# Optimization experiments

Measured on AMD Instinct MI355X. Metric: run time of the kernel, lower is better.

Reference implementation:

```python
import math, functools
import jax, jax.numpy as jnp
from jax import lax


D_MODEL = 1024
BATCH = 8
SEQ = 2048
DEPTH = 1
DEC_BATCH = 128
DEC_SEQ = 1

N_META = 16
D_MIX = D_MODEL
HG_WIDTH = D_MIX // 2
HG_HEAD_DIM = 128
HG_HEADS = HG_WIDTH // HG_HEAD_DIM
HG_CHUNK = 64
SSM_WIDTH = D_MIX - HG_WIDTH
SSM_HEAD_DIM = 64
SSM_HEADS = SSM_WIDTH // SSM_HEAD_DIM
SSM_GROUPS = 2
SSM_STATE = 128
SSM_CHUNK = 128
CONV_WIDTH = 4
CONV_DIM = SSM_WIDTH + 2 * SSM_GROUPS * SSM_STATE
D_FF = 2816
D_IN_PROJ = 4 * HG_WIDTH + SSM_WIDTH + CONV_DIM + SSM_HEADS
SPLITS = (HG_WIDTH, 2 * HG_WIDTH, 3 * HG_WIDTH, 4 * HG_WIDTH,
          4 * HG_WIDTH + SSM_WIDTH, 4 * HG_WIDTH + SSM_WIDTH + CONV_DIM)
EPS = 1e-6


def rmsnorm(x, w):
    xf = x.astype(jnp.float32)
    y = xf * lax.rsqrt(jnp.mean(xf * xf, axis=-1, keepdims=True) + EPS)
    return (y * w.astype(jnp.float32)).astype(x.dtype)


def swiglu(x, wg, wu, wd):
    return (jax.nn.silu(x @ wg) * (x @ wu)) @ wd


def forget_lower_bound(lb_logits, layer):
    return jnp.cumsum(jax.nn.softmax(lb_logits.astype(jnp.float32), axis=0), axis=0)[layer]


def hgrn2_chunked(q, k, v, logf, s0, chunk):
    bsz, seqlen, nh, _ = q.shape
    dv = v.shape[-1]
    n = seqlen // chunk

    def to_chunks(t):
        return jnp.moveaxis(t.reshape((bsz, n, chunk) + t.shape[2:]), 1, 0)

    causal = jnp.tril(jnp.ones((chunk, chunk), dtype=bool))[None, :, :, None, None]

    def step(s, inp):
        qc, kc, vc, lc = inp
        b = jnp.cumsum(lc, axis=1)
        decay = jnp.exp(jnp.where(causal, b[:, :, None] - b[:, None, :], -jnp.inf))
        scores = jnp.einsum('bthk,bshk,btshk->bhts', qc, kc, decay)
        o = (jnp.einsum('bhts,bshv->bthv', scores, vc)
             + jnp.einsum('bthk,bhkv->bthv', qc * jnp.exp(b), s))
        b_last = b[:, -1]
        s = (s * jnp.exp(b_last)[..., None]
             + jnp.einsum('bshk,bshv->bhkv', kc * jnp.exp(b_last[:, None] - b), vc))
        return s, o

    s, o = lax.scan(step, s0, (to_chunks(q), to_chunks(k), to_chunks(v), to_chunks(logf)))
    return jnp.moveaxis(o, 0, 1).reshape(bsz, seqlen, nh, dv), s


def ssd_chunked(x, dt, bm, cm, h0, chunk, a_neg):
    bsz, seqlen, nh, hp = x.shape
    ng, ns = bm.shape[2], bm.shape[3]
    rep = nh // ng
    n = seqlen // chunk

    def to_chunks(t):
        return jnp.moveaxis(t.reshape((bsz, n, chunk) + t.shape[2:]), 1, 0)

    causal = jnp.tril(jnp.ones((chunk, chunk), dtype=bool))
    a_g = a_neg.reshape(ng, rep)

    def step(h, inp):
        xc, dtc, bc, cc = inp
        cum = jnp.cumsum(dtc * a_g, axis=1)
        cum_t = jnp.moveaxis(cum, 1, -1)
        seg = jnp.exp(jnp.where(causal, cum_t[..., :, None] - cum_t[..., None, :], -jnp.inf))
        cb = jnp.einsum('btgn,bsgn->bgts', cc, bc)
        y = jnp.einsum('bgts,bgrts,bsgr,bsgrp->btgrp', cb, seg, dtc, xc)
        y = y + jnp.einsum('btgn,bgrpn,btgr->btgrp', cc, h, jnp.exp(cum))
        last = cum[:, -1]
        h = (h * jnp.exp(last)[..., None, None]
             + jnp.einsum('bsgn,bsgr,bsgrp->bgrpn', bc, dtc * jnp.exp(last[:, None] - cum), xc))
        return h, y

    xg = x.reshape(bsz, seqlen, ng, rep, hp)
    dtg = dt.reshape(bsz, seqlen, ng, rep)
    h, y = lax.scan(step, h0.reshape(bsz, ng, rep, hp, ns),
                    (to_chunks(xg), to_chunks(dtg), to_chunks(bm), to_chunks(cm)))
    return jnp.moveaxis(y, 0, 1).reshape(bsz, seqlen, nh, hp), h.reshape(bsz, nh, hp, ns)


def run_segments(scan_fn, chunk, segs, state, *seqs):
    outs = []
    off = 0
    for n in segs:
        o, state = scan_fn(*[s[:, off:off + n] for s in seqs], state, math.gcd(n, chunk))
        outs.append(o)
        off += n
    return jnp.concatenate(outs, axis=1), state


def causal_conv(xbc, buf, w, b):
    xp = jnp.concatenate([buf, xbc], axis=1)
    seqlen = xbc.shape[1]
    out = b + xp[:, 0:seqlen] * w[0]
    for j in range(1, CONV_WIDTH):
        out = out + xp[:, j:j + seqlen] * w[j]
    return jax.nn.silu(out), xp[:, xp.shape[1] - (CONV_WIDTH - 1):]


def decoder_layer(h, segs, s_hg, s_ssm, s_conv, lb, n1, w1g, w1u, w1d, nm, w_in, hg_norm,
                  conv_w, conv_b, dt_bias, a_log, d_skip, ssm_norm, w_out, n2, w2g, w2u, w2d):
    f32 = jnp.float32
    bsz, seqlen, _ = h.shape
    h = h + 0.5 * swiglu(rmsnorm(h, n1), w1g, w1u, w1d)
    u = rmsnorm(h, nm) @ w_in
    q, fz, iv, g, z, xbc, dt_raw = jnp.split(u, SPLITS, axis=-1)

    fz = fz.astype(f32)
    logf = jnp.log(lb + (1.0 - lb) * jax.nn.sigmoid(fz))
    kk = (1.0 - lb) * jax.nn.sigmoid(-fz)
    hg_shape = (bsz, seqlen, HG_HEADS, HG_HEAD_DIM)
    o_hg, s_hg = run_segments(hgrn2_chunked, HG_CHUNK, segs, s_hg.astype(f32),
                              jax.nn.silu(q.astype(f32)).reshape(hg_shape), kk.reshape(hg_shape),
                              iv.astype(f32).reshape(hg_shape), logf.reshape(hg_shape))
    o_hg = o_hg * lax.rsqrt(jnp.mean(o_hg * o_hg, axis=-1, keepdims=True) + EPS)
    o_hg = o_hg.reshape(bsz, seqlen, HG_WIDTH) * hg_norm.astype(f32) * jax.nn.silu(g.astype(f32))

    xbc_act, conv_buf = causal_conv(xbc.astype(f32), s_conv.astype(f32), conv_w.astype(f32), conv_b.astype(f32))
    xs, bm, cm = jnp.split(xbc_act, (SSM_WIDTH, SSM_WIDTH + SSM_GROUPS * SSM_STATE), axis=-1)
    xs = xs.reshape(bsz, seqlen, SSM_HEADS, SSM_HEAD_DIM)
    bm = bm.reshape(bsz, seqlen, SSM_GROUPS, SSM_STATE)
    cm = cm.reshape(bsz, seqlen, SSM_GROUPS, SSM_STATE)
    dt = jax.nn.softplus(dt_raw.astype(f32) + dt_bias.astype(f32))
    a_neg = -jnp.exp(a_log.astype(f32))
    y, s_ssm = run_segments(functools.partial(ssd_chunked, a_neg=a_neg), SSM_CHUNK, segs,
                            s_ssm.astype(f32), xs, dt, bm, cm)
    y = y + d_skip.astype(f32)[:, None] * xs
    yz = (y.reshape(bsz, seqlen, SSM_WIDTH) * jax.nn.silu(z.astype(f32))).reshape(bsz, seqlen, SSM_GROUPS, -1)
    yz = yz * lax.rsqrt(jnp.mean(yz * yz, axis=-1, keepdims=True) + EPS)
    yz = yz.reshape(bsz, seqlen, SSM_WIDTH) * ssm_norm.astype(f32)

    mix = jnp.concatenate([o_hg, yz], axis=-1).astype(h.dtype) @ w_out
    h = h + mix
    h = h + 0.5 * swiglu(rmsnorm(h, n2), w2g, w2u, w2d)
    return h, s_hg, s_ssm, conv_buf


def setup_inputs(seed: int = 0) -> dict:
    key = jax.random.key(seed)
    ks = jax.random.split(key, 32)
    f32 = jnp.float32

    def nrm(k, shape, scale):
        return scale * jax.random.normal(k, shape, f32)

    L = DEPTH
    dt0 = jnp.exp(jax.random.uniform(ks[20], (L, SSM_HEADS), f32, math.log(1e-3), math.log(1e-1)))
    return {
        'x_prompt': nrm(ks[0], (BATCH, SEQ, D_MODEL), 1.0),
        'x_sample': nrm(ks[1], (DEC_BATCH, DEC_SEQ, D_MODEL), 1.0),
        'state_hgrn': nrm(ks[2], (L, DEC_BATCH, HG_HEADS, HG_HEAD_DIM, HG_HEAD_DIM), 0.3),
        'state_ssm': nrm(ks[3], (L, DEC_BATCH, SSM_HEADS, SSM_HEAD_DIM, SSM_STATE), 0.1),
        'state_conv': nrm(ks[4], (L, DEC_BATCH, CONV_WIDTH - 1, CONV_DIM), 1.0),
        'meta_tokens': nrm(ks[5], (N_META, D_MODEL), 1.0),
        'lb_logits': nrm(ks[6], (L + 1, HG_WIDTH), 0.5),
        'norm_ffn1': 1.0 + nrm(ks[7], (L, D_MODEL), 0.02),
        'w_ffn1_gate': nrm(ks[8], (L, D_MODEL, D_FF), D_MODEL ** -0.5),
        'w_ffn1_up': nrm(ks[9], (L, D_MODEL, D_FF), D_MODEL ** -0.5),
        'w_ffn1_down': nrm(ks[10], (L, D_FF, D_MODEL), D_FF ** -0.5),
        'norm_mix': 1.0 + nrm(ks[11], (L, D_MODEL), 0.02),
        'w_in': nrm(ks[12], (L, D_MODEL, D_IN_PROJ), D_MODEL ** -0.5),
        'hg_norm': 1.0 + nrm(ks[13], (L, HG_WIDTH), 0.02),
        'conv_w': nrm(ks[14], (L, CONV_WIDTH, CONV_DIM), CONV_WIDTH ** -0.5),
        'conv_b': nrm(ks[15], (L, CONV_DIM), 0.01),
        'dt_bias': dt0 + jnp.log(-jnp.expm1(-dt0)),
        'a_log': jnp.log(jax.random.uniform(ks[21], (L, SSM_HEADS), f32, 1.0, 16.0)),
        'd_skip': 1.0 + nrm(ks[16], (L, SSM_HEADS), 0.1),
        'ssm_norm': 1.0 + nrm(ks[17], (L, SSM_WIDTH), 0.02),
        'w_out': nrm(ks[18], (L, D_MIX, D_MODEL), D_MIX ** -0.5),
        'norm_ffn2': 1.0 + nrm(ks[19], (L, D_MODEL), 0.02),
        'w_ffn2_gate': nrm(ks[22], (L, D_MODEL, D_FF), D_MODEL ** -0.5),
        'w_ffn2_up': nrm(ks[23], (L, D_MODEL, D_FF), D_MODEL ** -0.5),
        'w_ffn2_down': nrm(ks[24], (L, D_FF, D_MODEL), D_FF ** -0.5),
        'norm_final': 1.0 + nrm(ks[25], (D_MODEL,), 0.02),
    }


def reference(x_prompt, x_sample, state_hgrn, state_ssm, state_conv, meta_tokens, lb_logits,
              norm_ffn1, w_ffn1_gate, w_ffn1_up, w_ffn1_down, norm_mix, w_in, hg_norm, conv_w, conv_b,
              dt_bias, a_log, d_skip, ssm_norm, w_out, norm_ffn2, w_ffn2_gate, w_ffn2_up, w_ffn2_down,
              norm_final):
    f32 = jnp.float32
    bp, seq_p, _ = x_prompt.shape
    seq_s = x_sample.shape[1]
    meta = jnp.broadcast_to(meta_tokens.astype(x_prompt.dtype)[None], (bp, N_META, D_MODEL))
    hp = jnp.concatenate([meta, x_prompt], axis=1)
    hs = x_sample
    hg_p, ssm_p, conv_p, hg_s, ssm_s, conv_s = [], [], [], [], [], []
    for l in range(DEPTH):
        lb = forget_lower_bound(lb_logits, l)
        w = (norm_ffn1[l], w_ffn1_gate[l], w_ffn1_up[l], w_ffn1_down[l], norm_mix[l], w_in[l], hg_norm[l],
             conv_w[l], conv_b[l], dt_bias[l], a_log[l], d_skip[l], ssm_norm[l], w_out[l],
             norm_ffn2[l], w_ffn2_gate[l], w_ffn2_up[l], w_ffn2_down[l])
        hp, a, b, c = decoder_layer(
            hp, (N_META, seq_p),
            jnp.zeros((bp, HG_HEADS, HG_HEAD_DIM, HG_HEAD_DIM), f32),
            jnp.zeros((bp, SSM_HEADS, SSM_HEAD_DIM, SSM_STATE), f32),
            jnp.zeros((bp, CONV_WIDTH - 1, CONV_DIM), f32),
            lb, *w)
        hg_p.append(a)
        ssm_p.append(b)
        conv_p.append(c)
        hs, a, b, c = decoder_layer(hs, (seq_s,), state_hgrn[l], state_ssm[l], state_conv[l], lb, *w)
        hg_s.append(a)
        ssm_s.append(b)
        conv_s.append(c)
    y_prompt = rmsnorm(hp[:, N_META:], norm_final)
    y_sample = rmsnorm(hs, norm_final)
    dt_out = x_prompt.dtype
    hgrn_prompt = jnp.stack(hg_p).astype(dt_out)
    ssm_prompt = jnp.stack(ssm_p).astype(dt_out)
    conv_prompt = jnp.stack(conv_p).astype(dt_out)
    hgrn_sample = jnp.stack(hg_s).astype(dt_out)
    ssm_sample = jnp.stack(ssm_s).astype(dt_out)
    conv_sample = jnp.stack(conv_s).astype(dt_out)
    return (y_prompt, y_sample, hgrn_prompt, ssm_prompt, conv_prompt, hgrn_sample, ssm_sample, conv_sample)
```

## Files before the change

### kernel.hip

```cpp
#include <hip/hip_runtime.h>
#include <cstdio>
#include <cstdint>
namespace pg8 {
#define PG8_LAS __attribute__((address_space(3)))
typedef unsigned short bf16_t;
typedef short bf16x8 __attribute__((ext_vector_type(8)));
typedef float f32x4 __attribute__((ext_vector_type(4)));
typedef unsigned u32x4 __attribute__((ext_vector_type(4)));
constexpr int BM = 256, BK = 64, HALF = 128, HTB = HALF * BK * 2  , STAGE_BYTES = 8 * HTB, NXCD = 8, WGM = 8;

__host__ __device__ __forceinline__ int lds_byte(int r, int c) { const int st = (r >> 4) * 2 + (c >> 5), rr = r & 15, cc = c & 31, ob = rr * 64 + cc * 2; return st * 1024 + (ob ^ (((ob >> 9) & 1) << 5)); }
__host__ __device__ __forceinline__ void stage_rc(int b, int& R, int& C) { const int st = b / 1024, sb = b % 1024, swz = sb ^ (((sb >> 9) & 1) << 5); R = (st >> 1) * 16 + swz / 64; C = (st & 1) * 32 + (swz % 64) / 2; }
__host__ __device__ __forceinline__ int perm32(int rho) { const int n = rho >> 4, i = rho & 15; return 8 * (i >> 2) + 4 * n + (i & 3); }

struct Unit { int pm, pn, k0, nt, kind, slot; };
struct Gemm { const bf16_t* A; const bf16_t* Bt; int M, N, K, lda; };

struct MixOrder {
    int nM, nN, nwg, G, c, ppu, npieces, rounds, wgm;
    __host__ __device__ __forceinline__ void init(int nM_, int N, int K, int G_, int c_, int split, int wgm_) { wgm = wgm_; nM = nM_; nN = N / BM; nwg = nM * nN; G = G_; c = c_; ppu = K / (2 * BK); npieces = split ? nN * ppu : 0; rounds = (nwg + G - 1) / G; }
    __host__ __device__ __forceinline__ bool next(int i, Unit& u) const {
        if (i >= rounds) { const int p = (i - rounds) * G + c; if (p >= npieces) return false; u.pm = nM; u.pn = p / ppu; u.k0 = 2 * (p % ppu); u.nt = 2; u.kind = 1; u.slot = p; return true; }
        const long L = (long)i * G + c; if (L >= nwg) return false;
        int wgid = (int)L; { const int q = nwg / NXCD, r = nwg % NXCD, xcd = wgid % NXCD, off = wgid / NXCD; wgid = (xcd < r ? xcd * (q + 1) : r * (q + 1) + (xcd - r) * q) + off; }
// ... 22 lines not shown
        float rs8[8];
#pragma unroll
        for (int i = 0; i < 8; ++i) rs8[i] = RSTD[row0 + (i >> 2) * HALF + (i & 3) * 16];
#pragma unroll
        for (int ai = 0; ai < 2; ++ai)
#pragma unroll
            for (int m = 0; m < 4; ++m) {
                const int row = row0 + ai * HALF + m * 16;
                const float rs = rs8[ai * 4 + m];
                float h[8];
#pragma unroll
                for (int n = 0; n < 2; ++n)
#pragma unroll
                    for (int j = 0; j < 4; ++j) { const float g = acc[ai][0][m][n][j] * rs, up = acc[ai][1][m][n][j] * rs; h[n * 4 + j] = silu_f(g) * up; }
                u32x4 w; w.x = cvt_pk_bf16(h[0], h[1]); w.y = cvt_pk_bf16(h[2], h[3]); w.z = cvt_pk_bf16(h[4], h[5]); w.w = cvt_pk_bf16(h[6], h[7]);
                if (ldh) *(u32x4*)(H + (size_t)row * ldh + col0) = w;
                else *(u32x4*)(H + ((size_t)((row >> 8) * nkt + (col0 >> 6)) * 256 + (row & 255)) * 64 + (col0 & 63)) = w;
            }
    }
};

struct EpiResid {
    static constexpr bool PERM = false, AFTER_DRAIN = false;
    const float* R0; float* D0;
    const float* RX; float* DX;
    bf16_t* HB; float* SS; float scale; unsigned long long* gran;
    __device__ __forceinline__ void operator()(const f32x4 (&acc)[2][2][4][2], const Unit& u, int wr, int wc, int fr, int fq) const {
        const float* rb = u.pm < 64 ? R0 + (size_t)u.pm * BM * 1024 : RX;
        float* db = u.pm < 64 ? D0 + (size_t)u.pm * BM * 1024 : DX;
        const int col0 = u.pn * BM + wc * 32 + 4 * fq;
        f32x4 rn[2][2];
        { const size_t off0 = (size_t)(wr * 64 + fr) * 1024 + col0;
#pragma unroll
          for (int bj = 0; bj < 2; ++bj)
#pragma unroll
              for (int n = 0; n < 2; ++n) rn[bj][n] = *(const f32x4*)(rb + off0 + bj * HALF + n * 16); }
#pragma unroll
        for (int ai = 0; ai < 2; ++ai)
#pragma unroll
            for (int m = 0; m < 4; ++m) {
                int lrow = ai * HALF + wr * 64 + m * 16 + fr;
                asm volatile("" : "+v"(lrow));
                const size_t off = (size_t)lrow * 1024 + col0;
                f32x4 rc[2][2];
#pragma unroll
                for (int bj = 0; bj < 2; ++bj)
#pragma unroll
                    for (int n = 0; n < 2; ++n) rc[bj][n] = rn[bj][n];
                if (ai * 4 + m < 7) { const int nx = ai * 4 + m + 1; int lnx = (nx >> 2) * HALF + wr * 64 + (nx & 3) * 16 + fr; asm volatile("" : "+v"(lnx));
                    const size_t offn = (size_t)lnx * 1024 + col0;
#pragma unroll
                    for (int bj = 0; bj < 2; ++bj)
#pragma unroll
                        for (int n = 0; n < 2; ++n) rn[bj][n] = *(const f32x4*)(rb + offn + bj * HALF + n * 16); }
                float sq = 0.f;
#pragma unroll
                for (int bj = 0; bj < 2; ++bj)
#pragma unroll
                    for (int n = 0; n < 2; ++n) {
                        const f32x4 o = rc[bj][n] + acc[ai][bj][m][n] * scale;
                        *(f32x4*)(db + off + bj * HALF + n * 16) = o;
                        sq += (o[0] * o[0] + o[1] * o[1]) + (o[2] * o[2] + o[3] * o[3]);
                        if (HB) { u32x2 w; w.x = cvt_pk_bf16(o[0], o[1]); w.y = cvt_pk_bf16(o[2], o[3]); *(u32x2*)(HB + ((size_t)u.pm * BM + lrow) * 1024 + col0 + bj * HALF + n * 16) = w; }
                    }
                sq += __shfl_xor(sq, 16); sq += __shfl_xor(sq, 32);
                if (fq == 0) { if (gran) __hip_atomic_store(gran + ((size_t)u.pm * BM + lrow) * 16 + u.pn * 4 + wc, (1ull << 32) | (unsigned long long)__builtin_bit_cast(unsigned, sq), __ATOMIC_RELAXED, __HIP_MEMORY_SCOPE_AGENT);
                    else SS[((size_t)u.pm * BM + lrow) * 16 + u.pn * 4 + wc] = sq; }
                asm volatile("" ::: "memory");
            }
    }
};

struct EpiInproj {
    static constexpr bool PERM = true, AFTER_DRAIN = false;
    const float* RSTD; bf16_t* QZ; float* FZ; bf16_t* VB; bf16_t* GB; bf16_t* XBC; float* DT;
    const float* hgn; const float* dtb; float* convp; float* convs;
    __device__ __forceinline__ void operator()(const f32x4 (&acc)[2][2][4][2], const Unit& u, int wr, int wc, int fr, int fq) const {
        const int type = u.pn;
        const int row0 = u.pm * BM + wr * 64 + fr;
        float rs8[8];
#pragma unroll
        for (int i = 0; i < 8; ++i) rs8[i] = RSTD[row0 + (i >> 2) * HALF + (i & 3) * 16];
#pragma unroll
        for (int ai = 0; ai < 2; ++ai)
#pragma unroll
            for (int m = 0; m < 4; ++m) {
                const int row = row0 + ai * HALF + m * 16;
                const float rs = rs8[ai * 4 + m];
#pragma unroll
                for (int bj = 0; bj < 2; ++bj) {
                    const int c0 = 128 * bj + 32 * wc + 8 * fq;
                    float v[8];
// ... 189 lines not shown
constexpr size_t O_YP = 0, O_YS = O_YP + (size_t)MP * D, O_HGP = O_YS + (size_t)NSMP * D, O_SSP = O_HGP + (size_t)NBATCH * 4 * 128 * 128, O_CVP = O_SSP + (size_t)NBATCH * 8 * 64 * 128,
                 O_HGS = O_CVP + (size_t)NBATCH * 3 * 1024, O_SSS = O_HGS + (size_t)NSMP * 4 * 128 * 128, O_CVS = O_SSS + (size_t)NSMP * 8 * 64 * 128, O_END = O_CVS + (size_t)NSMP * 3 * 1024;
constexpr size_t KiB = 1024, MiB = 1u << 20;
constexpr size_t WS_CTL = 0, CTL_ZERO_BYTES = 1 * MiB;
constexpr size_t WS_WGU1 = 1 * MiB, WS_WD1 = 12 * MiB, WS_WIN = 17 * MiB + 512 * KiB, WS_WOUT = 25 * MiB, WS_WGU2 = 27 * MiB, WS_WD2 = 38 * MiB;
constexpr size_t WS_HB = 44 * MiB;
constexpr size_t WS_R = 77 * MiB;
constexpr size_t WS_H = WS_R;
constexpr size_t WS_QZ = 77 * MiB;
constexpr size_t WS_FZ = 110 * MiB;
constexpr size_t WS_VB = 143 * MiB;
constexpr size_t WS_GB = 160 * MiB;
constexpr size_t WS_XBC = 177 * MiB;
constexpr size_t WS_UM = 210 * MiB;
constexpr size_t WS_DT = 243 * MiB;
constexpr size_t WS_ER = 244 * MiB, WS_EL = 245 * MiB;
constexpr size_t WS_DCY = 246 * MiB;
constexpr size_t WS_LB = 246 * MiB + 512 * KiB;
constexpr size_t WS_HX0 = 247 * MiB, WS_HX = 248 * MiB;
constexpr size_t WS_SS1 = 249 * MiB, WS_SS2 = 250 * MiB + 256 * KiB, WS_SS3 = 251 * MiB + 512 * KiB, WS_SS4 = 252 * MiB + 768 * KiB;
constexpr size_t WS_END = 256 * MiB;
constexpr size_t UTH_ENT = 128 * 128;
constexpr size_t UM_ENT = 64 * 128;
static_assert(WS_HB + (size_t)M * 1024 * 2 <= WS_R && (1024 + 4) * UTH_ENT * 2 <= (size_t)M * 1024 * 2, "hb / UTH");
static_assert(WS_H + (size_t)M * FF * 2 <= WS_XBC && WS_QZ + (size_t)M * 2048 <= WS_FZ && WS_FZ + (size_t)M * 2048 <= WS_VB && WS_VB + (size_t)M * 1024 <= WS_GB && WS_GB + (size_t)M * 1024 <= WS_XBC, "map 1");
static_assert(WS_XBC + (size_t)M * 2048 <= WS_UM && WS_UM + (2048 + 8) * UM_ENT * 2 <= WS_DT && WS_DT + (size_t)M * 32 <= WS_ER && WS_SS4 + (size_t)M * 64 <= WS_END, "map 2");
constexpr int CW_BAR = 4096;
constexpr int RING_BYTES = 131072, LDSCTL_OFF = RING_BYTES, MISC_OFF = LDSCTL_OFF + 320, LDS_BYTES = 147456;

#define GAS __attribute__((address_space(1)))
#define LAS __attribute__((address_space(3)))
typedef unsigned short bf16;
typedef unsigned v4u __attribute__((ext_vector_type(4)));
typedef float f32x4 __attribute__((ext_vector_type(4)));
typedef float f32x16 __attribute__((ext_vector_type(16)));
typedef short bf16x8 __attribute__((ext_vector_type(8)));
typedef GAS unsigned gu32;
#define RLX_AGENT __ATOMIC_RELAXED, __HIP_MEMORY_SCOPE_AGENT
#define LDS_WAIT() asm volatile("s_waitcnt lgkmcnt(0)" ::: "memory")
#define VM_WAIT() asm volatile("s_waitcnt vmcnt(0)" ::: "memory")
typedef __bf16 bf16x2_t __attribute__((ext_vector_type(2)));
__device__ __forceinline__ unsigned pk2(float lo, float hi) { bf16x2_t v; v.x = (__bf16)lo; v.y = (__bf16)hi; return __builtin_bit_cast(unsigned, v); }
__device__ __forceinline__ unsigned f2bf(float f) { return (unsigned)__builtin_bit_cast(unsigned short, (__bf16)f); }
__device__ __forceinline__ float bf2f(unsigned short b) { return __builtin_bit_cast(float, (unsigned)b << 16); }
__device__ __forceinline__ float sigm(float x) { return __builtin_amdgcn_rcpf(1.0f + __expf(-x)); }
__device__ __forceinline__ float silu(float x) { return x * __builtin_amdgcn_rcpf(1.0f + __expf(-x)); }
#define XB_TMO      128
// ... 52 lines not shown
            const unsigned tg = og / nx;
            if (og + 1u == (tg + 1u) * nx) xb_add(&bar[XB_TOPGEN], 1u);
            else XB_SPIN(xb_ld(&bar[XB_TOPGEN]) == tg, bar);
            __builtin_amdgcn_fence(__ATOMIC_ACQUIRE, "agent");
            xb_add(&bar[XB_XGEN(b.x)], 1u);
            asm volatile("s_waitcnt vmcnt(0)" ::: "memory");
        } else {
            XB_SPIN(xb_ld(&bar[XB_XGEN(b.x)]) == gen, bar);
            __builtin_amdgcn_fence(__ATOMIC_ACQUIRE, "agent");
            asm volatile("s_waitcnt vmcnt(0)" ::: "memory");
        }
    }
    __syncthreads();
}
struct Frame {
    LAS unsigned char* lds;
    volatile LAS unsigned* MISC;
    gu32* ctl;
    int tid, lane, wave, vcu, G;
    GAS float* out; GAS unsigned char* ws;
};
#define WSP(T, off) ((T*)(F.ws + (off)))
#define OUTP(off) ((float*)(F.out + (off)))
constexpr int TAB_OFF = MISC_OFF + 256;
__device__ __forceinline__ const float* inp(const Frame& F, int k) {
    const unsigned long long v = ((const LAS unsigned long long*)(F.lds + TAB_OFF))[k];
    const unsigned lo = __builtin_amdgcn_readfirstlane((unsigned)v), hi = __builtin_amdgcn_readfirstlane((unsigned)(v >> 32));
    return (const float*)(const GAS float*)(((unsigned long long)hi << 32) | lo);
}
__device__ __forceinline__ float wave_sum(float v) {
#pragma unroll
    for (int o = 1; o < 64; o <<= 1) v += __shfl_xor(v, o);
    return v;
}
__device__ __forceinline__ float half_sum32(float v) {
#pragma unroll
    for (int o = 1; o < 32; o <<= 1) v += __shfl_xor(v, o);
    return v;
}
__device__ __forceinline__ float rowsum16(const float (&v)[16], int lane, int& rsel) {
    const bool b4 = (lane & 16) != 0, b3 = (lane & 8) != 0, b2 = (lane & 4) != 0, b1 = (lane & 2) != 0;
    float a[8], b[4], c2[2];
#pragma unroll
    for (int j = 0; j < 8; ++j) { const float t = __shfl_xor(b4 ? v[j] : v[j + 8], 16); a[j] = (b4 ? v[j + 8] : v[j]) + t; }
#pragma unroll
    for (int j = 0; j < 4; ++j) { const float t = __shfl_xor(b3 ? a[j] : a[j + 4], 8); b[j] = (b3 ? a[j + 4] : a[j]) + t; }
// ... 218 lines not shown
#pragma unroll
    for (int i = 0; i < 16; ++i) {
        const int t = rg * 16 + i; const float fz = FZL[t * 132 + c];
        const float sg = sigm(fz), f = lbc + (1.0f - lbc) * sg; float lf = __logf(f), k = (1.0f - lbc) * (1.0f - sg);
        if (t >= p.nvalid) { lf = 0.f; k = 0.f; }
        run += lf; bl[i] = run; kk[i] = k;
    }
    TOT[rg * 128 + c] = run;
    __syncthreads();
    const float t0 = TOT[c], t1 = TOT[128 + c], t2 = TOT[256 + c], t3 = TOT[384 + c];
    const float pre = rg == 0 ? 0.f : rg == 1 ? t0 : rg == 2 ? t0 + t1 : (t0 + t1) + t2;
    const float r = t0 + t1, blast = (t0 + t1) + (t2 + t3);
    unsigned pvv[8];
#pragma unroll
    for (int i = 0; i < 16; i += 2) pvv[i >> 1] = (unsigned)VL[(rg * 16 + i) * 136 + c] | ((unsigned)VL[(rg * 16 + i + 1) * 136 + c] << 16);
    *(LAS v4u*)(VT + c * 72 + rg * 16) = (v4u){pvv[0], pvv[1], pvv[2], pvv[3]}; *(LAS v4u*)(VT + c * 72 + rg * 16 + 8) = (v4u){pvv[4], pvv[5], pvv[6], pvv[7]};
    if (PASS == 1) {
        unsigned pkk[8];
#pragma unroll
        for (int i = 0; i < 16; i += 2) pkk[i >> 1] = pk2(kk[i] * __expf(r - (pre + bl[i])), kk[i + 1] * __expf(r - (pre + bl[i + 1])));
        *(LAS v4u*)(KT + c * 72 + rg * 16) = (v4u){pkk[0], pkk[1], pkk[2], pkk[3]}; *(LAS v4u*)(KT + c * 72 + rg * 16 + 8) = (v4u){pkk[4], pkk[5], pkk[6], pkk[7]};
        if (rg == 0) { WSP(float, WS_ER)[(size_t)p.eidx * 512 + 128 * h + c] = __expf(r); WSP(float, WS_EL)[(size_t)p.eidx * 512 + 128 * h + c] = __expf(blast - r); }
        __syncthreads();
        bf16* UT = WSP(bf16, WS_HB) + (size_t)p.ent * UTH_ENT;
        LAS bf16* OUT = (LAS bf16*)(L + 2048);
        const int vt = w >> 1;
#pragma unroll
        for (int q = 0; q < 2; ++q) {
            const int kt = (w & 1) * 2 + q;
            f32x16 acc = ZERO16;
            mma32_ll<64>(acc, VT + vt * 32 * 72, 72, KT + kt * 32 * 72, 72, lane);
#pragma unroll
            for (int reg = 0; reg < 16; ++reg) OUT[(vt * 32 + rowreg(reg, lane)) * 136 + kt * 32 + (lane & 31)] = (bf16)f2bf(acc[reg]);
        }
        __syncthreads();
#pragma unroll
        for (int i = 0; i < 4; ++i) { const int idx = tid + 512 * i, row = idx >> 4, pc = idx & 15; *(GAS v4u*)(UT + (size_t)row * 128 + pc * 8) = *(const LAS v4u*)(OUT + row * 136 + pc * 8); }
        __syncthreads();
    } else {
#pragma unroll
        for (int i = 0; i < 2; ++i) { const int idx = tid + 512 * i; *(LAS v4u*)((LAS bf16*)(L + 2048) + (idx >> 4) * 136 + (idx & 15) * 8) = gbr[i]; }
#pragma unroll
        for (int i = 0; i < 16; ++i) {
            const int t = rg * 16 + i; const float b = pre + bl[i];
            QN[t * 136 + c] = (bf16)f2bf(bf2f(QN[t * 136 + c]) * __expf(b - r));
            KN[t * 136 + c] = (bf16)f2bf(kk[i] * __expf(r - b));
        }
        __syncthreads();
        bf16x8 sfr[8];
        load_frags8(WSP(bf16, WS_HB) + (size_t)p.ent * UTH_ENT + (size_t)(w & 3) * 32 * 128, 128, lane, sfr);
        if (w < 4) {
            const int tm = w >> 1, sn = w & 1;
            f32x16 acc = ZERO16;
            if (!(tm == 0 && sn == 1)) mma32_ll<128>(acc, QN + tm * 32 * 136, 136, KN + sn * 32 * 136, 136, lane);
#pragma unroll
            for (int reg = 0; reg < 16; ++reg) { const int t = tm * 32 + rowreg(reg, lane), s = sn * 32 + (lane & 31);
                PP[t * 72 + s] = (s <= t) ? (bf16)f2bf(acc[reg]) : (bf16)0; }
        }
        __syncthreads();
        const int tm = w >> 2, vn = w & 3;
        f32x16 acc = ZERO16;
        mma32_ll<64>(acc, PP + tm * 32 * 72, 72, VT + vn * 32 * 72, 72, lane);
        mma32_lf8(acc, QN + tm * 32 * 136, 136, sfr, lane);
        { float sqv[16]; int rsel;
#pragma unroll
          for (int reg = 0; reg < 16; ++reg) sqv[reg] = acc[reg] * acc[reg];
          const float sq = rowsum16(sqv, lane, rsel); if ((lane & 1) == 0) PART[(tm * 32 + rowreg(rsel, lane)) * 4 + vn] = sq; }
        __syncthreads();
        if (tid < 64) RS[tid] = 1.0f / sqrtf(((PART[tid * 4] + PART[tid * 4 + 1]) + (PART[tid * 4 + 2] + PART[tid * 4 + 3])) * (1.0f / 128.0f) + EPS);
        __syncthreads();
        bf16* QZ = WSP(bf16, WS_QZ);
        LAS bf16* OUT = (LAS bf16*)(L + 2048);
#pragma unroll
// ... 197 lines not shown
#pragma unroll
            for (int reg = 0; reg < 16; ++reg) { const int t = tm * 32 + rowreg(reg, lane);
                const float v = bf2f((unsigned short)((reg & 1) ? (yzp[tm][reg >> 1] >> 16) : (yzp[tm][reg >> 1] & 0xffffu)));
                OUT[t * 264 + chn] = (bf16)f2bf(v * RS[t] * nw); }
        __syncthreads();
#pragma unroll
        for (int i = 0; i < 4; ++i) { const int idx = tid + 512 * i, row = idx >> 5, pc = idx & 31; *(GAS v4u*)(QZ + (size_t)(rowbase + row) * 1024 + 512 + 256 * g + pc * 8) = *(const LAS v4u*)(OUT + row * 264 + pc * 8); }
        __syncthreads();
    }
}
__device__ __forceinline__ void unpack8(const v4u u, float (&f)[8]) {
    f[0] = bf2f((unsigned short)(u.x & 0xffffu)); f[1] = bf2f((unsigned short)(u.x >> 16)); f[2] = bf2f((unsigned short)(u.y & 0xffffu)); f[3] = bf2f((unsigned short)(u.y >> 16));
    f[4] = bf2f((unsigned short)(u.z & 0xffffu)); f[5] = bf2f((unsigned short)(u.z >> 16)); f[6] = bf2f((unsigned short)(u.w & 0xffffu)); f[7] = bf2f((unsigned short)(u.w >> 16));
}
__device__ __forceinline__ void p4b_scan(Frame& F) {
    const int gt = F.vcu * (NWAVES * 64) + F.tid, NT = F.G * NWAVES * 64;
    const float* ER = WSP(float, WS_ER); const float* EL = WSP(float, WS_EL); const float* DCY = WSP(float, WS_DCY);
    for (int idx = gt; idx < 131072; idx += NT) {
        float S[8];
#pragma unroll
        for (int j = 0; j < 8; ++j) S[j] = 0.f;
        if (idx < 65536) {
            const int bh = idx >> 11, rem = idx & 2047, v = rem >> 4, kd8 = (rem & 15) * 8, b = bh >> 2, h = bh & 3;
            bf16* UTH = WSP(bf16, WS_HB) + (size_t)v * 128 + kd8;
            {
                float uu[8]; unpack8(*(const GAS v4u*)(UTH + (size_t)(1024 + h) * UTH_ENT), uu);
                const float* el = EL + (size_t)256 * 512 + 128 * h + kd8;
#pragma unroll
                for (int j = 0; j < 8; ++j) S[j] = el[j] * uu[j];
            }
            for (int c0 = 0; c0 < NCH; c0 += 8) {
                v4u u[8]; f32x4 er[8][2], el[8][2];
#pragma unroll
                for (int q = 0; q < 8; ++q) { const size_t e = (size_t)(b * 32 + c0 + q);
                    u[q] = *(const GAS v4u*)(UTH + (size_t)(bh * 32 + c0 + q) * UTH_ENT);
                    er[q][0] = *(const GAS f32x4*)(ER + e * 512 + 128 * h + kd8); er[q][1] = *(const GAS f32x4*)(ER + e * 512 + 128 * h + kd8 + 4);
                    el[q][0] = *(const GAS f32x4*)(EL + e * 512 + 128 * h + kd8); el[q][1] = *(const GAS f32x4*)(EL + e * 512 + 128 * h + kd8 + 4); }
#pragma unroll
                for (int q = 0; q < 8; ++q) { float uu[8], sp[8]; unpack8(u[q], uu);
#pragma unroll
                    for (int j = 0; j < 8; ++j) { sp[j] = er[q][j >> 2][j & 3] * S[j]; S[j] = el[q][j >> 2][j & 3] * (sp[j] + uu[j]); }
                    *(GAS v4u*)(UTH + (size_t)(bh * 32 + c0 + q) * UTH_ENT) = (v4u){pk2(sp[0], sp[1]), pk2(sp[2], sp[3]), pk2(sp[4], sp[5]), pk2(sp[6], sp[7])}; }
            }
            float* o = OUTP(O_HGP) + ((size_t)bh * 128 + kd8) * 128 + v;
#pragma unroll
            for (int j = 0; j < 8; ++j) o[(size_t)j * 128] = S[j];
        } else {
            const int i2 = idx - 65536, bhd = i2 >> 10, rem = i2 & 1023, p_ = rem >> 4, n8 = (rem & 15) * 8, head = bhd & 7;
            bf16* UM = WSP(bf16, WS_UM) + (size_t)p_ * 128 + n8;
            {   float uu[8]; unpack8(*(const GAS v4u*)(UM + (size_t)(2048 + head) * UM_ENT), uu);
#pragma unroll
                for (int j = 0; j < 8; ++j) S[j] = uu[j]; }
            for (int c0 = 0; c0 < NCH; c0 += 8) {
                v4u u[8]; float d[8];
#pragma unroll
                for (int q = 0; q < 8; ++q) { u[q] = *(const GAS v4u*)(UM + (size_t)(bhd * 32 + c0 + q) * UM_ENT); d[q] = DCY[bhd * 32 + c0 + q]; }
#pragma unroll
                for (int q = 0; q < 8; ++q) { float uu[8], sp[8]; unpack8(u[q], uu);
#pragma unroll
                    for (int j = 0; j < 8; ++j) { sp[j] = S[j]; S[j] = d[q] * S[j] + uu[j]; }
                    *(GAS v4u*)(UM + (size_t)(bhd * 32 + c0 + q) * UM_ENT) = (v4u){pk2(sp[0], sp[1]), pk2(sp[2], sp[3]), pk2(sp[4], sp[5]), pk2(sp[6], sp[7])}; }
            }
            float* o = OUTP(O_SSP) + ((size_t)bhd * 64 + p_) * 128 + n8;
            *(GAS f32x4*)o = (f32x4){S[0], S[1], S[2], S[3]}; *(GAS f32x4*)(o + 4) = (f32x4){S[4], S[5], S[6], S[7]};
        }
    }
}
__device__ __forceinline__ void hgrn_decode(Frame& F, int smp, int h) {
    LAS float* OS = (LAS float*)F.lds;
    LAS float* RED = (LAS float*)(F.lds + 8192);
    const int tid = F.tid, row = ROW_SMP + smp, v4 = (tid & 31) * 4, kg = tid >> 5;
    const float* FZ = WSP(float, WS_FZ); const bf16* VB = WSP(bf16, WS_VB); bf16* QZ = WSP(bf16, WS_QZ); const float* LB = WSP(float, WS_LB);
    const float* Sin = inp(F, 2) + (size_t)(smp * 4 + h) * 16384; float* Sout = OUTP(O_HGS) + (size_t)(smp * 4 + h) * 16384;
    f32x4 vv; { const unsigned long long raw = *(const GAS unsigned long long*)(VB + (size_t)row * 512 + 128 * h + v4);
        vv = (f32x4){bf2f((unsigned short)raw), bf2f((unsigned short)(raw >> 16)), bf2f((unsigned short)(raw >> 32)), bf2f((unsigned short)(raw >> 48))}; }
    f32x4 o = (f32x4){0.f, 0.f, 0.f, 0.f};
    f32x4 st[8]; float fzv[8], lbv[8], qv[8];
#pragma unroll
    for (int j = 0; j < 8; ++j) { const int kd = kg * 8 + j;
        st[j] = *(const GAS f32x4*)(Sin + (size_t)kd * 128 + v4);
        fzv[j] = FZ[(size_t)row * 512 + 128 * h + kd]; lbv[j] = LB[128 * h + kd]; qv[j] = bf2f(QZ[(size_t)row * 1024 + 128 * h + kd]); }
// ... 133 lines not shown
#define HB WSP(bf16, WS_HB)
#define HH WSP(bf16, WS_H)
#define QZ WSP(bf16, WS_QZ)
#define SS1 WSP(float, WS_SS1)
#define SS2 WSP(float, WS_SS2)
#define SS3 WSP(float, WS_SS3)
#define SS4 WSP(float, WS_SS4)
#define RS2 (WSP(float, WS_SS1) + 32768)
#define RS3 (WSP(float, WS_SS1) + 65536)
#define YP (OUTP(O_YP))
#define HX0 WSP(float, WS_HX0)
#define HX WSP(float, WS_HX)

    constexpr int split = SPLIT ? 1 : 0;
#define SLABS WSP(float, WS_XBC)
    if (IN(0)) REP(0) { if (rep_ == 1) xcd_barrier(bar); PHASE_LOCAL(); p0_prologue(F); } SEAM(0);
    if (IN(1)) REP(1) { if (rep_ == 1) xcd_barrier(bar); PHASE_LOCAL();
        pg8::Gemm g{HB, WSP(bf16, WS_WGU1), M, 2 * FF, D, D}; pg8::MixOrder S; S.init(65, 2 * FF, D, F.G, (int)blockIdx.x, 0, WGM_GU);
        pg8::EpiSwiglu E{HH, SS1, LDH, FF / 64};
        pg8::gemm_phase<pg8::EpiSwiglu, pg8::MixOrder, GP_ALIGN, GP_SP2>(F.lds, g, S, E, nullptr);
    } SEAM(1);
    if (IN(2)) REP(2) { if (rep_ == 1) xcd_barrier(bar); PHASE_LOCAL();
        pg8::Gemm g{HH, WSP(bf16, WS_WD1), M, D, FF, LDH}; pg8::MixOrder S; S.init(split ? 64 : 65, D, FF, F.G, (int)blockIdx.x, split, WGM_DN);
        pg8::EpiResid E{inp(F, 0), YP, HX0, HX, HB, SS2, 0.5f, nullptr};
        pg8::gemm_phase<pg8::EpiResid, pg8::MixOrder, GP_ALIGN, GP_SP2>(F.lds, g, S, E, SLABS);
    } SEAM(2);
    if (IN(3)) REP(3) { if (rep_ == 1) xcd_barrier(bar); PHASE_LOCAL(); fix_extra<FF / 128>(F, split, SLABS, HX0, HX, HB, SS2, RS2, 0.5f); } SEAM(3);
    if (IN(4)) REP(4) { if (rep_ == 1) xcd_barrier(bar); PHASE_LOCAL();
        pg8::Gemm g{HB, WSP(bf16, WS_WIN), M, NINP, D, D}; pg8::MixOrder S; S.init(65, NINP, D, F.G, (int)blockIdx.x, 0, WGM_IN);
        pg8::EpiInproj E{RS2, QZ, WSP(float, WS_FZ), WSP(bf16, WS_VB), WSP(bf16, WS_GB), WSP(bf16, WS_XBC), WSP(float, WS_DT), inp(F, 13), inp(F, 16), OUTP(O_CVP), OUTP(O_CVS)};
        pg8::gemm_phase<pg8::EpiInproj, pg8::MixOrder, GP_ALIGN, GP_SP2>(F.lds, g, S, E, nullptr);
    } SEAM(4);
    if (IN(5)) REP(5) { if (rep_ == 1) xcd_barrier(bar); PHASE_LOCAL(); p4a(F, rep_ == 0); } SEAM(5);
    if (IN(6)) REP(6) { if (rep_ == 1) xcd_barrier(bar); PHASE_LOCAL(); p4b_scan(F); } SEAM(6);
    if (IN(7)) REP(7) { if (rep_ == 1) xcd_barrier(bar); PHASE_LOCAL(); p4c(F); } SEAM(7);
    if (IN(8)) REP(8) { if (rep_ == 1) xcd_barrier(bar); PHASE_LOCAL();
        pg8::Gemm g{QZ, WSP(bf16, WS_WOUT), M, D, D, D}; pg8::MixOrder S; S.init(split ? 64 : 65, D, D, F.G, (int)blockIdx.x, split, WGM_DN);
        pg8::EpiResid E{YP, YP, HX, HX, HB, SS3, 1.0f, nullptr};
        pg8::gemm_phase<pg8::EpiResid, pg8::MixOrder, GP_ALIGN, GP_SP2>(F.lds, g, S, E, SLABS);
    } SEAM(8);
    if (IN(9)) REP(9) { if (rep_ == 1) xcd_barrier(bar); PHASE_LOCAL(); fix_extra<D / 128>(F, split, SLABS, HX, HX, HB, SS3, RS3, 1.0f);
        if (split) { GAS v4u* z = (GAS v4u*)(F.ws + WS_UM); for (int i = F.vcu * (NWAVES * 64) + F.tid; i < 131072; i += F.G * NWAVES * 64) z[i] = (v4u){0u, 0u, 0u, 0u}; } }
    if (IN(10)) REP(10) { if (rep_ == 1) xcd_barrier(bar); PHASE_LOCAL();
        pg8::Gemm g{HB, WSP(bf16, WS_WGU2), M, 2 * FF, D, D}; pg8::MixOrder S; S.init(65, 2 * FF, D, F.G, (int)blockIdx.x, 0, WGM_GU);
        pg8::EpiSwiglu E{HH, RS3, LDH, FF / 64};
        pg8::gemm_phase<pg8::EpiSwiglu, pg8::MixOrder, GP_ALIGN, GP_SP2>(F.lds, g, S, E, nullptr);
    } SEAM(10);
    if (IN(11)) REP(11) { if (rep_ == 1) xcd_barrier(bar); PHASE_LOCAL();
        pg8::Gemm g{HH, WSP(bf16, WS_WD2), M, D, FF, LDH}; pg8::MixOrder S; S.init(split ? 64 : 65, D, FF, F.G, (int)blockIdx.x, split, WGM_DN);
        pg8::EpiResid E{YP, YP, HX, HX, nullptr, SS4, 0.5f, split ? (unsigned long long*)(F.ws + WS_UM) : nullptr};
        pg8::gemm_phase<pg8::EpiResid, pg8::MixOrder, GP_ALIGN, GP_SP2>(F.lds, g, S, E, SLABS);
        if constexpr (SPLIT) {
            pg8::Unit u; S.next(0, u);
            VM_WAIT(); __syncthreads();
            unsigned long long* gp = (unsigned long long*)(F.ws + WS_UM) + (size_t)u.pm * 256 * 16;
            float* yb = YP + (size_t)u.pm * 256 * 1024 + u.pn * 256 + 4 * F.lane;
            const f32x4 w = *(const GAS f32x4*)(inp(F, 25) + u.pn * 256 + 4 * F.lane);
            float tot[8];
            { unsigned long long x[8]; unsigned spins = 0;
              for (;;) { bool ok = true;
#pragma unroll
                  for (int j = 0; j < 8; ++j) { x[j] = __hip_atomic_load(gp + (size_t)F.wave * 512 + F.lane + 64 * j, __ATOMIC_RELAXED, __HIP_MEMORY_SCOPE_AGENT); ok = ok && ((unsigned)(x[j] >> 32) == 1u); }
                  if (__all(ok) || ++spins > (1u << 18)) break; __builtin_amdgcn_s_sleep(4); }
#pragma unroll
              for (int j = 0; j < 8; ++j) { float v = __builtin_bit_cast(float, (unsigned)x[j]); v += __shfl_xor(v, 1); v += __shfl_xor(v, 2); v += __shfl_xor(v, 4); v += __shfl_xor(v, 8); tot[j] = v; } }
            f32x4 o[32];
#pragma unroll
            for (int i = 0; i < 32; ++i) o[i] = *(const GAS f32x4*)(yb + (size_t)(F.wave * 32 + i) * 1024);
#pragma unroll
            for (int r = 0; r < 32; ++r) { const float rs = __builtin_amdgcn_rsqf(__builtin_bit_cast(float, __builtin_amdgcn_readlane(__builtin_bit_cast(int, tot[r >> 2]), (r & 3) * 16)) * (1.0f / 1024.0f) + EPS);
                *(GAS f32x4*)(yb + (size_t)(F.wave * 32 + r) * 1024) = o[r] * rs * w; }
        }
    } SEAM(11);
    if (IN(12)) REP(12) { if (rep_ == 1) xcd_barrier(bar); PHASE_LOCAL(); p8_final<FF / 128>(F, split, SLABS); }
#undef SLABS
#undef IN
#undef SEAM
#undef HB
#undef HH
#undef QZ
#undef SS1
#undef SS2
#undef SS3
#undef SS4
#undef RS2
#undef RS3
#undef YP
#undef HX0
#undef HX
}

extern "C" void kernel_launch(void* const* d_in, const int* in_sizes, int n_in, void* d_out, int out_size, void* d_ws, size_t ws_size, hipStream_t stream) {
    static int grid = 0;
    if (grid == 0) {
// ... 26 lines not shown
```

Measured before the change: 1.053 ms.

## Carry prompt residual stream in bf16 instead of fp32 between residual GEMM epilogues

The residual epilogues for the prompt rows now read the residual from the bf16 copy HB instead of an fp32 buffer, and skip writing the fp32 residual to y_prompt. The final split path dequantizes HB for the last RMSNorm. This frees the y_prompt region, which now holds the HGRN scan UTH scratch. The change also shrinks the chunk-scan unroll from 8 to 4. It cuts fp32 residual traffic and register pressure, but the residual stream is rounded to bf16 at each layer step, which can lower accuracy.

```diff
diff --git a/kernel.hip b/kernel.hip
--- a/kernel.hip
+++ b/kernel.hip
@@ -68,52 +68,77 @@
 
 struct EpiResid {
     static constexpr bool PERM = false, AFTER_DRAIN = false;
-    const float* R0; float* D0;
+    const bf16_t* RB; float* D0;
     const float* RX; float* DX;
     bf16_t* HB; float* SS; float scale; unsigned long long* gran;
     __device__ __forceinline__ void operator()(const f32x4 (&acc)[2][2][4][2], const Unit& u, int wr, int wc, int fr, int fq) const {
-        const float* rb = u.pm < 64 ? R0 + (size_t)u.pm * BM * 1024 : RX;
-        float* db = u.pm < 64 ? D0 + (size_t)u.pm * BM * 1024 : DX;
         const int col0 = u.pn * BM + wc * 32 + 4 * fq;
-        f32x4 rn[2][2];
-        { const size_t off0 = (size_t)(wr * 64 + fr) * 1024 + col0;
-#pragma unroll
-          for (int bj = 0; bj < 2; ++bj)
-#pragma unroll
-              for (int n = 0; n < 2; ++n) rn[bj][n] = *(const f32x4*)(rb + off0 + bj * HALF + n * 16); }
-#pragma unroll
-        for (int ai = 0; ai < 2; ++ai)
-#pragma unroll
-            for (int m = 0; m < 4; ++m) {
-                int lrow = ai * HALF + wr * 64 + m * 16 + fr;
-                asm volatile("" : "+v"(lrow));
-                const size_t off = (size_t)lrow * 1024 + col0;
-                f32x4 rc[2][2];
-#pragma unroll
-                for (int bj = 0; bj < 2; ++bj)
-#pragma unroll
-                    for (int n = 0; n < 2; ++n) rc[bj][n] = rn[bj][n];
-                if (ai * 4 + m < 7) { const int nx = ai * 4 + m + 1; int lnx = (nx >> 2) * HALF + wr * 64 + (nx & 3) * 16 + fr; asm volatile("" : "+v"(lnx));
-                    const size_t offn = (size_t)lnx * 1024 + col0;
+        if (u.pm < 64) {
+            const bf16_t* rb = RB + (size_t)u.pm * BM * 1024; float* db = D0 ? D0 + (size_t)u.pm * BM * 1024 : nullptr;
+            u32x2 rn[2][2];
+            { const size_t off0 = (size_t)(wr * 64 + fr) * 1024 + col0;
+#pragma unroll
+              for (int bj = 0; bj < 2; ++bj)
+#pragma unroll
+                  for (int n = 0; n < 2; ++n) rn[bj][n] = *(const u32x2*)(rb + off0 + bj * HALF + n * 16); }
+#pragma unroll
+            for (int ai = 0; ai < 2; ++ai)
+#pragma unroll
+                for (int m = 0; m < 4; ++m) {
+                    int lrow = ai * HALF + wr * 64 + m * 16 + fr;
+                    asm volatile("" : "+v"(lrow));
+                    const size_t off = (size_t)lrow * 1024 + col0;
+                    u32x2 rc[2][2];
 #pragma unroll
                     for (int bj = 0; bj < 2; ++bj)
 #pragma unroll
-                        for (int n = 0; n < 2; ++n) rn[bj][n] = *(const f32x4*)(rb + offn + bj * HALF + n * 16); }
-                float sq = 0.f;
-#pragma unroll
-                for (int bj = 0; bj < 2; ++bj)
-#pragma unroll
-                    for (int n = 0; n < 2; ++n) {
-                        const f32x4 o = rc[bj][n] + acc[ai][bj][m][n] * scale;
-                        *(f32x4*)(db + off + bj * HALF + n * 16) = o;
-                        sq += (o[0] * o[0] + o[1] * o[1]) + (o[2] * o[2] + o[3] * o[3]);
-                        if (HB) { u32x2 w; w.x = cvt_pk_bf16(o[0], o[1]); w.y = cvt_pk_bf16(o[2], o[3]); *(u32x2*)(HB + ((size_t)u.pm * BM + lrow) * 1024 + col0 + bj * HALF + n * 16) = w; }
-                    }
-                sq += __shfl_xor(sq, 16); sq += __shfl_xor(sq, 32);
-                if (fq == 0) { if (gran) __hip_atomic_store(gran + ((size_t)u.pm * BM + lrow) * 16 + u.pn * 4 + wc, (1ull << 32) | (unsigned long long)__builtin_bit_cast(unsigned, sq), __ATOMIC_RELAXED, __HIP_MEMORY_SCOPE_AGENT);
-                    else SS[((size_t)u.pm * BM + lrow) * 16 + u.pn * 4 + wc] = sq; }
-                asm volatile("" ::: "memory");
-            }
+                        for (int n = 0; n < 2; ++n) rc[bj][n] = rn[bj][n];
+                    if (ai * 4 + m < 7) { const int nx = ai * 4 + m + 1; int lnx = (nx >> 2) * HALF + wr * 64 + (nx & 3) * 16 + fr; asm volatile("" : "+v"(lnx));
+                        const size_t offn = (size_t)lnx * 1024 + col0;
+#pragma unroll
+                        for (int bj = 0; bj < 2; ++bj)
+#pragma unroll
+                            for (int n = 0; n < 2; ++n) rn[bj][n] = *(const u32x2*)(rb + offn + bj * HALF + n * 16); }
+                    float sq = 0.f;
+#pragma unroll
+                    for (int bj = 0; bj < 2; ++bj)
+#pragma unroll
+                        for (int n = 0; n < 2; ++n) {
+                            const u32x2 rr = rc[bj][n];
+                            const f32x4 r = (f32x4){__builtin_bit_cast(float, rr.x << 16), __builtin_bit_cast(float, rr.x & 0xffff0000u), __builtin_bit_cast(float, rr.y << 16), __builtin_bit_cast(float, rr.y & 0xffff0000u)};
+                            const f32x4 o = r + acc[ai][bj][m][n] * scale;
+                            if (db) *(f32x4*)(db + off + bj * HALF + n * 16) = o;
+                            sq += (o[0] * o[0] + o[1] * o[1]) + (o[2] * o[2] + o[3] * o[3]);
+                            if (HB) { u32x2 w; w.x = cvt_pk_bf16(o[0], o[1]); w.y = cvt_pk_bf16(o[2], o[3]); *(u32x2*)(HB + ((size_t)u.pm * BM + lrow) * 1024 + col0 + bj * HALF + n * 16) = w; }
+                        }
+                    sq += __shfl_xor(sq, 16); sq += __shfl_xor(sq, 32);
+                    if (fq == 0) { if (gran) __hip_atomic_store(gran + ((size_t)u.pm * BM + lrow) * 16 + u.pn * 4 + wc, (1ull << 32) | (unsigned long long)__builtin_bit_cast(unsigned, sq), __ATOMIC_RELAXED, __HIP_MEMORY_SCOPE_AGENT);
+                        else SS[((size_t)u.pm * BM + lrow) * 16 + u.pn * 4 + wc] = sq; }
+                    asm volatile("" ::: "memory");
+                }
+        } else {
+#pragma unroll
+            for (int ai = 0; ai < 2; ++ai)
+#pragma unroll
+                for (int m = 0; m < 4; ++m) {
+                    int lrow = ai * HALF + wr * 64 + m * 16 + fr;
+                    asm volatile("" : "+v"(lrow));
+                    const size_t off = (size_t)lrow * 1024 + col0;
+                    float sq = 0.f;
+#pragma unroll
+                    for (int bj = 0; bj < 2; ++bj)
+#pragma unroll
+                        for (int n = 0; n < 2; ++n) {
+                            const f32x4 o = *(const f32x4*)(RX + off + bj * HALF + n * 16) + acc[ai][bj][m][n] * scale;
+                            *(f32x4*)(DX + off + bj * HALF + n * 16) = o;
+                            sq += (o[0] * o[0] + o[1] * o[1]) + (o[2] * o[2] + o[3] * o[3]);
+                            if (HB) { u32x2 w; w.x = cvt_pk_bf16(o[0], o[1]); w.y = cvt_pk_bf16(o[2], o[3]); *(u32x2*)(HB + ((size_t)u.pm * BM + lrow) * 1024 + col0 + bj * HALF + n * 16) = w; }
+                        }
+                    sq += __shfl_xor(sq, 16); sq += __shfl_xor(sq, 32);
+                    if (fq == 0) SS[((size_t)u.pm * BM + lrow) * 16 + u.pn * 4 + wc] = sq;
+                    asm volatile("" ::: "memory");
+                }
+        }
     }
 };
 
@@ -349,7 +374,7 @@
 constexpr size_t WS_END = 256 * MiB;
 constexpr size_t UTH_ENT = 128 * 128;
 constexpr size_t UM_ENT = 64 * 128;
-static_assert(WS_HB + (size_t)M * 1024 * 2 <= WS_R && (1024 + 4) * UTH_ENT * 2 <= (size_t)M * 1024 * 2, "hb / UTH");
+static_assert(WS_HB + (size_t)M * 1024 * 2 <= WS_R && (1024 + 4) * UTH_ENT * 2 <= (size_t)MP * D * 4, "hb / UTH (in the y_prompt output region)");
 static_assert(WS_H + (size_t)M * FF * 2 <= WS_XBC && WS_QZ + (size_t)M * 2048 <= WS_FZ && WS_FZ + (size_t)M * 2048 <= WS_VB && WS_VB + (size_t)M * 1024 <= WS_GB && WS_GB + (size_t)M * 1024 <= WS_XBC, "map 1");
 static_assert(WS_XBC + (size_t)M * 2048 <= WS_UM && WS_UM + (2048 + 8) * UM_ENT * 2 <= WS_DT && WS_DT + (size_t)M * 32 <= WS_ER && WS_SS4 + (size_t)M * 64 <= WS_END, "map 2");
 constexpr int CW_BAR = 4096;
@@ -448,6 +473,7 @@
 };
 #define WSP(T, off) ((T*)(F.ws + (off)))
 #define OUTP(off) ((float*)(F.out + (off)))
+#define UTHP ((bf16*)OUTP(O_YP))
 constexpr int TAB_OFF = MISC_OFF + 256;
 __device__ __forceinline__ const float* inp(const Frame& F, int k) {
     const unsigned long long v = ((const LAS unsigned long long*)(F.lds + TAB_OFF))[k];
@@ -712,7 +738,7 @@
         *(LAS v4u*)(KT + c * 72 + rg * 16) = (v4u){pkk[0], pkk[1], pkk[2], pkk[3]}; *(LAS v4u*)(KT + c * 72 + rg * 16 + 8) = (v4u){pkk[4], pkk[5], pkk[6], pkk[7]};
         if (rg == 0) { WSP(float, WS_ER)[(size_t)p.eidx * 512 + 128 * h + c] = __expf(r); WSP(float, WS_EL)[(size_t)p.eidx * 512 + 128 * h + c] = __expf(blast - r); }
         __syncthreads();
-        bf16* UT = WSP(bf16, WS_HB) + (size_t)p.ent * UTH_ENT;
+        bf16* UT = UTHP + (size_t)p.ent * UTH_ENT;
         LAS bf16* OUT = (LAS bf16*)(L + 2048);
         const int vt = w >> 1;
 #pragma unroll
@@ -738,7 +764,7 @@
         }
         __syncthreads();
         bf16x8 sfr[8];
-        load_frags8(WSP(bf16, WS_HB) + (size_t)p.ent * UTH_ENT + (size_t)(w & 3) * 32 * 128, 128, lane, sfr);
+        load_frags8(UTHP + (size_t)p.ent * UTH_ENT + (size_t)(w & 3) * 32 * 128, 128, lane, sfr);
         if (w < 4) {
             const int tm = w >> 1, sn = w & 1;
             f32x16 acc = ZERO16;
@@ -982,22 +1008,22 @@
         for (int j = 0; j < 8; ++j) S[j] = 0.f;
         if (idx < 65536) {
             const int bh = idx >> 11, rem = idx & 2047, v = rem >> 4, kd8 = (rem & 15) * 8, b = bh >> 2, h = bh & 3;
-            bf16* UTH = WSP(bf16, WS_HB) + (size_t)v * 128 + kd8;
+            bf16* UTH = UTHP + (size_t)v * 128 + kd8;
             {
                 float uu[8]; unpack8(*(const GAS v4u*)(UTH + (size_t)(1024 + h) * UTH_ENT), uu);
                 const float* el = EL + (size_t)256 * 512 + 128 * h + kd8;
 #pragma unroll
                 for (int j = 0; j < 8; ++j) S[j] = el[j] * uu[j];
             }
-            for (int c0 = 0; c0 < NCH; c0 += 8) {
-                v4u u[8]; f32x4 er[8][2], el[8][2];
-#pragma unroll
-                for (int q = 0; q < 8; ++q) { const size_t e = (size_t)(b * 32 + c0 + q);
+            for (int c0 = 0; c0 < NCH; c0 += 4) {
+                v4u u[4]; f32x4 er[4][2], el[4][2];
+#pragma unroll
+                for (int q = 0; q < 4; ++q) { const size_t e = (size_t)(b * 32 + c0 + q);
                     u[q] = *(const GAS v4u*)(UTH + (size_t)(bh * 32 + c0 + q) * UTH_ENT);
                     er[q][0] = *(const GAS f32x4*)(ER + e * 512 + 128 * h + kd8); er[q][1] = *(const GAS f32x4*)(ER + e * 512 + 128 * h + kd8 + 4);
                     el[q][0] = *(const GAS f32x4*)(EL + e * 512 + 128 * h + kd8); el[q][1] = *(const GAS f32x4*)(EL + e * 512 + 128 * h + kd8 + 4); }
 #pragma unroll
-                for (int q = 0; q < 8; ++q) { float uu[8], sp[8]; unpack8(u[q], uu);
+                for (int q = 0; q < 4; ++q) { float uu[8], sp[8]; unpack8(u[q], uu);
 #pragma unroll
                     for (int j = 0; j < 8; ++j) { sp[j] = er[q][j >> 2][j & 3] * S[j]; S[j] = el[q][j >> 2][j & 3] * (sp[j] + uu[j]); }
                     *(GAS v4u*)(UTH + (size_t)(bh * 32 + c0 + q) * UTH_ENT) = (v4u){pk2(sp[0], sp[1]), pk2(sp[2], sp[3]), pk2(sp[4], sp[5]), pk2(sp[6], sp[7])}; }
@@ -1011,12 +1037,12 @@
             {   float uu[8]; unpack8(*(const GAS v4u*)(UM + (size_t)(2048 + head) * UM_ENT), uu);
 #pragma unroll
                 for (int j = 0; j < 8; ++j) S[j] = uu[j]; }
-            for (int c0 = 0; c0 < NCH; c0 += 8) {
-                v4u u[8]; float d[8];
-#pragma unroll
-                for (int q = 0; q < 8; ++q) { u[q] = *(const GAS v4u*)(UM + (size_t)(bhd * 32 + c0 + q) * UM_ENT); d[q] = DCY[bhd * 32 + c0 + q]; }
-#pragma unroll
-                for (int q = 0; q < 8; ++q) { float uu[8], sp[8]; unpack8(u[q], uu);
+            for (int c0 = 0; c0 < NCH; c0 += 4) {
+                v4u u[4]; float d[4];
+#pragma unroll
+                for (int q = 0; q < 4; ++q) { u[q] = *(const GAS v4u*)(UM + (size_t)(bhd * 32 + c0 + q) * UM_ENT); d[q] = DCY[bhd * 32 + c0 + q]; }
+#pragma unroll
+                for (int q = 0; q < 4; ++q) { float uu[8], sp[8]; unpack8(u[q], uu);
 #pragma unroll
                     for (int j = 0; j < 8; ++j) { sp[j] = S[j]; S[j] = d[q] * S[j] + uu[j]; }
                     *(GAS v4u*)(UM + (size_t)(bhd * 32 + c0 + q) * UM_ENT) = (v4u){pk2(sp[0], sp[1]), pk2(sp[2], sp[3]), pk2(sp[4], sp[5]), pk2(sp[6], sp[7])}; }
@@ -1196,7 +1222,7 @@
     } SEAM(1);
     if (IN(2)) REP(2) { if (rep_ == 1) xcd_barrier(bar); PHASE_LOCAL();
         pg8::Gemm g{HH, WSP(bf16, WS_WD1), M, D, FF, LDH}; pg8::MixOrder S; S.init(split ? 64 : 65, D, FF, F.G, (int)blockIdx.x, split, WGM_DN);
-        pg8::EpiResid E{inp(F, 0), YP, HX0, HX, HB, SS2, 0.5f, nullptr};
+        pg8::EpiResid E{HB, nullptr, HX0, HX, HB, SS2, 0.5f, nullptr};
         pg8::gemm_phase<pg8::EpiResid, pg8::MixOrder, GP_ALIGN, GP_SP2>(F.lds, g, S, E, SLABS);
     } SEAM(2);
     if (IN(3)) REP(3) { if (rep_ == 1) xcd_barrier(bar); PHASE_LOCAL(); fix_extra<FF / 128>(F, split, SLABS, HX0, HX, HB, SS2, RS2, 0.5f); } SEAM(3);
@@ -1210,7 +1236,7 @@
     if (IN(7)) REP(7) { if (rep_ == 1) xcd_barrier(bar); PHASE_LOCAL(); p4c(F); } SEAM(7);
     if (IN(8)) REP(8) { if (rep_ == 1) xcd_barrier(bar); PHASE_LOCAL();
         pg8::Gemm g{QZ, WSP(bf16, WS_WOUT), M, D, D, D}; pg8::MixOrder S; S.init(split ? 64 : 65, D, D, F.G, (int)blockIdx.x, split, WGM_DN);
-        pg8::EpiResid E{YP, YP, HX, HX, HB, SS3, 1.0f, nullptr};
+        pg8::EpiResid E{HB, nullptr, HX, HX, HB, SS3, 1.0f, nullptr};
         pg8::gemm_phase<pg8::EpiResid, pg8::MixOrder, GP_ALIGN, GP_SP2>(F.lds, g, S, E, SLABS);
     } SEAM(8);
     if (IN(9)) REP(9) { if (rep_ == 1) xcd_barrier(bar); PHASE_LOCAL(); fix_extra<D / 128>(F, split, SLABS, HX, HX, HB, SS3, RS3, 1.0f);
@@ -1222,12 +1248,13 @@
     } SEAM(10);
     if (IN(11)) REP(11) { if (rep_ == 1) xcd_barrier(bar); PHASE_LOCAL();
         pg8::Gemm g{HH, WSP(bf16, WS_WD2), M, D, FF, LDH}; pg8::MixOrder S; S.init(split ? 64 : 65, D, FF, F.G, (int)blockIdx.x, split, WGM_DN);
-        pg8::EpiResid E{YP, YP, HX, HX, nullptr, SS4, 0.5f, split ? (unsigned long long*)(F.ws + WS_UM) : nullptr};
-        pg8::gemm_phase<pg8::EpiResid, pg8::MixOrder, GP_ALIGN, GP_SP2>(F.lds, g, S, E, SLABS);
         if constexpr (SPLIT) {
+            pg8::EpiResid E{HB, nullptr, HX, HX, HB, SS4, 0.5f, (unsigned long long*)(F.ws + WS_UM)};
+            pg8::gemm_phase<pg8::EpiResid, pg8::MixOrder, GP_ALIGN, GP_SP2>(F.lds, g, S, E, SLABS);
             pg8::Unit u; S.next(0, u);
             VM_WAIT(); __syncthreads();
             unsigned long long* gp = (unsigned long long*)(F.ws + WS_UM) + (size_t)u.pm * 256 * 16;
+            const bf16* hb = HB + (size_t)u.pm * 256 * 1024 + u.pn * 256 + 4 * F.lane;
             float* yb = YP + (size_t)u.pm * 256 * 1024 + u.pn * 256 + 4 * F.lane;
             const f32x4 w = *(const GAS f32x4*)(inp(F, 25) + u.pn * 256 + 4 * F.lane);
             float tot[8];
@@ -1238,12 +1265,17 @@
                   if (__all(ok) || ++spins > (1u << 18)) break; __builtin_amdgcn_s_sleep(4); }
 #pragma unroll
               for (int j = 0; j < 8; ++j) { float v = __builtin_bit_cast(float, (unsigned)x[j]); v += __shfl_xor(v, 1); v += __shfl_xor(v, 2); v += __shfl_xor(v, 4); v += __shfl_xor(v, 8); tot[j] = v; } }
-            f32x4 o[32];
-#pragma unroll
-            for (int i = 0; i < 32; ++i) o[i] = *(const GAS f32x4*)(yb + (size_t)(F.wave * 32 + i) * 1024);
+            unsigned long long o[32];
+#pragma unroll
+            for (int i = 0; i < 32; ++i) o[i] = *(const GAS unsigned long long*)(hb + (size_t)(F.wave * 32 + i) * 1024);
 #pragma unroll
             for (int r = 0; r < 32; ++r) { const float rs = __builtin_amdgcn_rsqf(__builtin_bit_cast(float, __builtin_amdgcn_readlane(__builtin_bit_cast(int, tot[r >> 2]), (r & 3) * 16)) * (1.0f / 1024.0f) + EPS);
-                *(GAS f32x4*)(yb + (size_t)(F.wave * 32 + r) * 1024) = o[r] * rs * w; }
+                const unsigned lo = (unsigned)o[r], hi = (unsigned)(o[r] >> 32);
+                const f32x4 v = (f32x4){__builtin_bit_cast(float, lo << 16), __builtin_bit_cast(float, lo & 0xffff0000u), __builtin_bit_cast(float, hi << 16), __builtin_bit_cast(float, hi & 0xffff0000u)};
+                *(GAS f32x4*)(yb + (size_t)(F.wave * 32 + r) * 1024) = v * rs * w; }
+        } else {
+            pg8::EpiResid E{HB, YP, HX, HX, nullptr, SS4, 0.5f, nullptr};
+            pg8::gemm_phase<pg8::EpiResid, pg8::MixOrder, GP_ALIGN, GP_SP2>(F.lds, g, S, E, SLABS);
         }
     } SEAM(11);
     if (IN(12)) REP(12) { if (rep_ == 1) xcd_barrier(bar); PHASE_LOCAL(); p8_final<FF / 128>(F, split, SLABS); }
```

Result: faster. 993.8 us (median of 2 runs) (-5.7%).
